# Kernel tuning notes

Hardware: AMD Instinct MI355X
Metric: run time of the kernel (lower is better)

## Reference

```python
"""Hybrid decoder layer (Griffin-style gated parallel merge): differential softmax attention (NoPE)
and chunked gated DeltaNet run side by side on the same RMS-normalised residual stream.
Hymba-style meta tokens are prepended and dropped at the end.

Inputs:  x (BATCH, SEQ, D_MODEL) float32, meta_tokens (N_META, D_MODEL), per-layer parameters
         stacked on a leading DEPTH axis, final_norm_w (D_MODEL,).
Output:  (BATCH, SEQ, D_MODEL).
"""
import math
import jax, jax.numpy as jnp
from jax import lax
import numpy as np

D_MODEL = 1024
BATCH = 2
SEQ = 8192
DEPTH = 1

N_META = 16
NORM_EPS = 1e-6
ATT_HEADS = 8
ATT_QK_DIM = 64
ATT_V_DIM = 2 * ATT_QK_DIM
ATT_QK_WIDTH = ATT_HEADS * 2 * ATT_QK_DIM
ATT_WIDTH = ATT_HEADS * ATT_V_DIM
Q_BLOCK = 128
DN_HEADS = 8
DN_K_DIM = 128
DN_V_DIM = 128
DN_KEY_WIDTH = DN_HEADS * DN_K_DIM
DN_WIDTH = DN_HEADS * DN_V_DIM
DN_CONV = 4
DN_CONV_CH = 2 * DN_KEY_WIDTH + DN_WIDTH
DN_CHUNK = 64
IN_SIZES = (ATT_QK_WIDTH, ATT_QK_WIDTH, ATT_WIDTH, ATT_WIDTH,
            DN_KEY_WIDTH, DN_KEY_WIDTH, DN_WIDTH, DN_WIDTH, DN_HEADS, DN_HEADS,
            D_MODEL, D_MODEL)
IN_DIM = sum(IN_SIZES)


def rms_norm(x, w):
    xf = x.astype(jnp.float32)
    y = xf * lax.rsqrt(jnp.mean(xf * xf, axis=-1, keepdims=True) + NORM_EPS)
    return (y * w.astype(jnp.float32)).astype(x.dtype)


def l2_normalize(x):
    xf = x.astype(jnp.float32)
    return (xf * lax.rsqrt(jnp.sum(xf * xf, axis=-1, keepdims=True) + 1e-6)).astype(x.dtype)


def causal_depthwise_conv(x, w):
    K, C = w.shape
    return lax.conv_general_dilated(x, w[:, None, :].astype(x.dtype), window_strides=(1,),
                                    padding=[(K - 1, 0)], dimension_numbers=('NWC', 'WIO', 'NWC'),
                                    feature_group_count=C)


def diff_attention(q, k, v, lam):
    B, L, H, _, dh = q.shape
    nb = -(-L // Q_BLOCK)
    lq = nb * Q_BLOCK
    qp = jnp.pad(q, ((0, 0), (0, lq - L), (0, 0), (0, 0), (0, 0)))
    qb = qp.reshape(B, nb, Q_BLOCK, H, 2, dh).transpose(1, 0, 2, 3, 4, 5)
    k_pos = jnp.arange(L)
    scale = dh ** -0.5

    def one_block(args):
        q_blk, start = args
        s = jnp.einsum('bqhmd,bkhmd->bhmqk', q_blk, k).astype(jnp.float32) * scale
        q_pos = start + jnp.arange(Q_BLOCK)
        causal = k_pos[None, :] <= q_pos[:, None]
        p = jax.nn.softmax(jnp.where(causal, s, -jnp.inf), axis=-1)
        pd = p[:, :, 0] - lam * p[:, :, 1]
        return jnp.einsum('bhqk,bkhd->bqhd', pd.astype(v.dtype), v)

    out = lax.map(one_block, (qb, jnp.arange(nb) * Q_BLOCK))
    return out.transpose(1, 0, 2, 3, 4).reshape(B, lq, H, -1)[:, :L]


def gated_delta_chunked(q, k, v, beta, g):
    B, Lp, H, dk = q.shape
    dv = v.shape[-1]
    n = Lp // DN_CHUNK

    def chunks(t):
        return t.reshape(B, n, DN_CHUNK, H, -1).transpose(0, 3, 1, 2, 4).astype(jnp.float32)

    q, k, v = chunks(q), chunks(k), chunks(v)
    beta = chunks(beta[..., None])[..., 0]
    gc = jnp.cumsum(chunks(g[..., None])[..., 0], axis=-1)
    incl = jnp.tril(jnp.ones((DN_CHUNK, DN_CHUNK), dtype=bool))
    strict = jnp.tril(jnp.ones((DN_CHUNK, DN_CHUNK), dtype=bool), -1)
    diff = gc[..., :, None] - gc[..., None, :]
    decay = jnp.where(incl, jnp.exp(jnp.where(incl, diff, 0.0)), 0.0)
    kb = k * beta[..., None]
    m = jnp.where(strict, jnp.einsum('bhnid,bhnjd->bhnij', kb, k) * decay, 0.0)
    eye = jnp.eye(DN_CHUNK, dtype=jnp.float32)
    t_inv = lax.linalg.triangular_solve(m + eye, jnp.broadcast_to(eye, m.shape), left_side=True,
                                        lower=True, unit_diagonal=True)
    u = jnp.einsum('bhnij,bhnjd->bhnid', t_inv, v * beta[..., None])
    w = jnp.einsum('bhnij,bhnjd->bhnid', t_inv, kb * jnp.exp(gc)[..., None])
    a_intra = jnp.einsum('bhnid,bhnjd->bhnij', q, k) * decay
    q_dec = q * jnp.exp(gc)[..., None]
    k_dec = k * jnp.exp(gc[..., -1:] - gc)[..., None]
    chunk_decay = jnp.exp(gc[..., -1])

    def step(state, inp):
        u_c, w_c, a_c, qd_c, kd_c, cd_c = inp
        v_new = u_c - jnp.einsum('bhcd,bhde->bhce', w_c, state)
        o_c = jnp.einsum('bhcd,bhde->bhce', qd_c, state) + jnp.einsum('bhij,bhje->bhie', a_c, v_new)
        state = state * cd_c[..., None, None] + jnp.einsum('bhcd,bhce->bhde', kd_c, v_new)
        return state, o_c

    xs = tuple(jnp.moveaxis(t, 2, 0) for t in (u, w, a_intra, q_dec, k_dec, chunk_decay))
    s0 = jnp.zeros((B, H, dk, dv), jnp.float32)
    _, o = lax.scan(step, s0, xs)
    return o.transpose(1, 0, 3, 2, 4).reshape(B, Lp, H, dv)


def hybrid_layer(h, layer_idx, norm_w, w_in, lambda_q1, lambda_k1, lambda_q2, lambda_k2,
                 attn_norm_w, conv_w, a_log, dt_bias, dn_norm_w, w_branch_attn, w_branch_delta, w_out):
    B, L, _ = h.shape
    hn = rms_norm(h, norm_w)
    proj = hn @ w_in.astype(h.dtype)
    offs = np.cumsum(IN_SIZES)[:-1].tolist()
    aq, ak, av, az, dq, dk, dv, dz, db, da, ga, gd = jnp.split(proj, offs, axis=-1)

    lam_init = 0.8 - 0.6 * math.exp(-0.3 * layer_idx)
    f32 = jnp.float32
    lam = (jnp.exp(jnp.sum(lambda_q1.astype(f32) * lambda_k1.astype(f32)))
           - jnp.exp(jnp.sum(lambda_q2.astype(f32) * lambda_k2.astype(f32))) + lam_init)
    qa = aq.reshape(B, L, ATT_HEADS, 2, ATT_QK_DIM)
    ka = ak.reshape(B, L, ATT_HEADS, 2, ATT_QK_DIM)
    va = av.reshape(B, L, ATT_HEADS, ATT_V_DIM)
    o_a = diff_attention(qa, ka, va, lam)
    o_a = (rms_norm(o_a, attn_norm_w) * (1.0 - lam_init)).reshape(B, L, ATT_WIDTH)
    y_a = (o_a * jax.nn.silu(az)) @ w_branch_attn.astype(h.dtype)

    qkv = jnp.concatenate([dq, dk, dv], axis=-1)
    qkv = jax.nn.silu(causal_depthwise_conv(qkv, conv_w))
    cq, ck, cv = jnp.split(qkv, [DN_KEY_WIDTH, 2 * DN_KEY_WIDTH], axis=-1)
    q = l2_normalize(cq.reshape(B, L, DN_HEADS, DN_K_DIM)) * (DN_K_DIM ** -0.5)
    k = l2_normalize(ck.reshape(B, L, DN_HEADS, DN_K_DIM))
    v = cv.reshape(B, L, DN_HEADS, DN_V_DIM)
    beta = jax.nn.sigmoid(db.astype(f32))
    g = -jnp.exp(a_log.astype(f32)) * jax.nn.softplus(da.astype(f32) + dt_bias.astype(f32))
    pad = (-N_META) % DN_CHUNK

    def pad_front(t):
        return jnp.pad(t, [(0, 0), (pad, 0)] + [(0, 0)] * (t.ndim - 2))

    o_d = gated_delta_chunked(pad_front(q), pad_front(k), pad_front(v), pad_front(beta), pad_front(g))
    o_d = rms_norm(o_d[:, pad:].astype(h.dtype), dn_norm_w).reshape(B, L, DN_WIDTH)
    y_d = (o_d * jax.nn.silu(dz)) @ w_branch_delta.astype(h.dtype)

    merged = jax.nn.sigmoid(ga) * y_a + jax.nn.sigmoid(gd) * y_d
    return merged @ w_out.astype(h.dtype)


def setup_inputs(seed: int = 0) -> dict:
    key = jax.random.key(seed)
    ks = jax.random.split(key, 20)
    nrm = jax.random.normal
    dt = jnp.exp(jax.random.uniform(ks[8], (DEPTH, DN_HEADS)) * (math.log(0.1) - math.log(0.001))
                 + math.log(0.001))
    return {
        'x': nrm(ks[0], (BATCH, SEQ, D_MODEL), jnp.float32),
        'meta_tokens': nrm(ks[1], (N_META, D_MODEL), jnp.float32),
        'norm_w': 1.0 + 0.02 * nrm(ks[2], (DEPTH, D_MODEL), jnp.float32),
        'w_in': nrm(ks[3], (DEPTH, D_MODEL, IN_DIM), jnp.float32) * D_MODEL ** -0.5,
        'lambda_q1': 0.1 * nrm(ks[4], (DEPTH, ATT_QK_DIM), jnp.float32),
        'lambda_k1': 0.1 * nrm(ks[5], (DEPTH, ATT_QK_DIM), jnp.float32),
        'lambda_q2': 0.1 * nrm(ks[6], (DEPTH, ATT_QK_DIM), jnp.float32),
        'lambda_k2': 0.1 * nrm(ks[7], (DEPTH, ATT_QK_DIM), jnp.float32),
        'attn_norm_w': 1.0 + 0.02 * nrm(ks[9], (DEPTH, ATT_V_DIM), jnp.float32),
        'conv_w': nrm(ks[10], (DEPTH, DN_CONV, DN_CONV_CH), jnp.float32) * DN_CONV ** -0.5,
        'a_log': jnp.log(jax.random.uniform(ks[11], (DEPTH, DN_HEADS), jnp.float32, 1.0, 16.0)),
        'dt_bias': dt + jnp.log(-jnp.expm1(-dt)),
        'dn_norm_w': 1.0 + 0.02 * nrm(ks[12], (DEPTH, DN_V_DIM), jnp.float32),
        'w_branch_attn': nrm(ks[13], (DEPTH, ATT_WIDTH, D_MODEL), jnp.float32) * ATT_WIDTH ** -0.5,
        'w_branch_delta': nrm(ks[14], (DEPTH, DN_WIDTH, D_MODEL), jnp.float32) * DN_WIDTH ** -0.5,
        'w_out': nrm(ks[15], (DEPTH, D_MODEL, D_MODEL), jnp.float32) * D_MODEL ** -0.5,
        'final_norm_w': 1.0 + 0.02 * nrm(ks[16], (D_MODEL,), jnp.float32),
    }


def reference(x, meta_tokens, norm_w, w_in, lambda_q1, lambda_k1, lambda_q2, lambda_k2,
              attn_norm_w, conv_w, a_log, dt_bias, dn_norm_w, w_branch_attn, w_branch_delta,
              w_out, final_norm_w):
    B = x.shape[0]
    meta = jnp.broadcast_to(meta_tokens[None].astype(x.dtype), (B, N_META, D_MODEL))
    h = jnp.concatenate([meta, x], axis=1)
    for l in range(DEPTH):
        h = h + hybrid_layer(h, l, norm_w[l], w_in[l], lambda_q1[l], lambda_k1[l], lambda_q2[l],
                             lambda_k2[l], attn_norm_w[l], conv_w[l], a_log[l], dt_bias[l],
                             dn_norm_w[l], w_branch_attn[l], w_branch_delta[l], w_out[l])
    return rms_norm(h, final_norm_w)[:, N_META:]
```

## Files before the change

### kernel.hip

```cpp
#include <hip/hip_runtime.h>
#include <hip/hip_cooperative_groups.h>
#include <stdint.h>
#include <stdio.h>
namespace cg = cooperative_groups;

typedef unsigned short u16;
typedef __attribute__((ext_vector_type(8))) short bf16x8;
typedef __attribute__((ext_vector_type(16))) float f32x16;
typedef __attribute__((ext_vector_type(4))) unsigned u32x4;

constexpr int SEQ = 8192, NMETA = 16, LTOK = 8208, DM = 1024, NTOK = 16416, NX = 16384;
constexpr int LPAD = 8256, NCH = 129, INDIM = 10256;
constexpr float QSCALE = 0.125f * 1.44269504088896f;

constexpr size_t OFF_AQ = 0;
constexpr size_t OFF_AK = 33619968;
constexpr size_t OFF_AVT = 67436544;
constexpr size_t OFF_DX = 101253120;
constexpr size_t OFF_HALO = 202702848;
constexpr size_t OFF_EXTRA = 207458304;
constexpr size_t OFF_W3 = 243388416;
constexpr size_t OFF_BETA = 249679872;
constexpr size_t OFF_G = 250208256;
constexpr size_t OFF_PSQ = 250736640;
constexpr size_t OFF_PSUM = 252850176;
constexpr size_t OFF_CTL = 253898752;
constexpr size_t WS_END = 253902848;
constexpr size_t OFF_BAR = OFF_CTL + 2048;
constexpr int SMEM_BYTES = 73728;
constexpr int P2_SPLIT = 24;

struct Params {
  const float* x; const float* meta; const float* norm_w; const float* w_in;
  const float* lq1; const float* lk1; const float* lq2; const float* lk2;
  const float* attn_norm_w; const float* conv_w; const float* a_log; const float* dt_bias;
  const float* dn_norm_w; const float* w_a; const float* w_d; const float* w_o; const float* final_w;
  float* out; unsigned char* ws;
};

typedef __bf16 bf16x2_t __attribute__((ext_vector_type(2)));
typedef float f32x2_t __attribute__((ext_vector_type(2)));
__device__ __forceinline__ unsigned cvtpk(float lo, float hi) { f32x2_t v = {lo, hi}; bf16x2_t b = __builtin_convertvector(v, bf16x2_t); return __builtin_bit_cast(unsigned, b); }
__device__ __forceinline__ u16 f2bf(float f) { return (u16)(cvtpk(f, 0.f) & 0xffffu); }
__device__ __forceinline__ float bf2f(u16 v) { return __uint_as_float(((unsigned)v) << 16); }
__device__ __forceinline__ float bflo(unsigned v) { return __uint_as_float(v << 16); }
__device__ __forceinline__ float bfhi(unsigned v) { return __uint_as_float(v & 0xffff0000u); }
__device__ __forceinline__ float sigmoidf_(float x) { return 1.f / (1.f + __expf(-x)); }
__device__ __forceinline__ float siluf_(float x) { return x / (1.f + __expf(-x)); }
__device__ __forceinline__ f32x16 mfma32(bf16x8 a, bf16x8 b, f32x16 c) { return __builtin_amdgcn_mfma_f32_32x32x16_bf16(a, b, c, 0, 0, 0); }
__device__ __forceinline__ float wave_sum(float v) {
#pragma unroll
  for (int o = 32; o > 0; o >>= 1) v += __shfl_xor(v, o);
  return v;
}

__device__ __forceinline__ int ltid() { int t = threadIdx.x; asm volatile("" : "+v"(t)); return t; }

__device__ __forceinline__ void lds_barrier() { asm volatile("s_waitcnt lgkmcnt(0)\n\ts_barrier" ::: "memory"); }

__device__ __forceinline__ void grid_barrier(unsigned* ctr, const unsigned k) {
  __syncthreads();
  if (threadIdx.x == 0) {
    __hip_atomic_fetch_add(ctr, 1u, __ATOMIC_RELEASE, __HIP_MEMORY_SCOPE_AGENT);
    const unsigned target = k * gridDim.x;
    while (__hip_atomic_load(ctr, __ATOMIC_RELAXED, __HIP_MEMORY_SCOPE_AGENT) < target) __builtin_amdgcn_s_sleep(1);
    __builtin_amdgcn_fence(__ATOMIC_ACQUIRE, "agent");
  }
  __syncthreads();
}

__device__ __forceinline__ bool tile_map(int i, int xcd, int MT, int NT, int& mt, int& nt) {
  int cm = (MT - xcd + 7) >> 3;
  int ag = i / (8 * NT);
  if (ag * 8 >= cm) return false;
  int gs = cm - ag * 8; if (gs > 8) gs = 8;
  int j = i - ag * 8 * NT;
  if (j >= gs * NT) return false;
  int al = j % gs; nt = j / gs;
  mt = xcd + 8 * (8 * ag + al);
  return true;
}

template <class ARowF, class KOffF>
__device__ __forceinline__ void gemm_kloop(f32x16 (&acc)[2][2], ARowF arow, KOffF koff, const u16* __restrict__ Bt, int m0, int n0, unsigned char* smem) {
  const int tid = ltid(), lane = tid & 63, wave = tid >> 6;
  const int wm = wave >> 1, wn = wave & 1;
  const int lr = tid >> 3, lc = tid & 7;
  const int l31 = lane & 31, hf = lane >> 5;
  u16* sA = (u16*)smem; u16* sB = sA + 2 * 128 * 72;
  const u16* pa0 = arow(m0 + lr) + lc * 8; const u16* pa1 = arow(m0 + lr + 32) + lc * 8;
  const u16* pa2 = arow(m0 + lr + 64) + lc * 8; const u16* pa3 = arow(m0 + lr + 96) + lc * 8;
  const u16* pb0 = Bt + (size_t)(n0 + lr) * 1024 + lc * 8;
  u32x4 ra0, ra1, ra2, ra3, rb0, rb1, rb2, rb3;
  {
    const size_t ko = koff(0);
    ra0 = *(const u32x4*)(pa0 + ko); ra1 = *(const u32x4*)(pa1 + ko); ra2 = *(const u32x4*)(pa2 + ko); ra3 = *(const u32x4*)(pa3 + ko);
    rb0 = *(const u32x4*)(pb0); rb1 = *(const u32x4*)(pb0 + 32 * 1024); rb2 = *(const u32x4*)(pb0 + 64 * 1024); rb3 = *(const u32x4*)(pb0 + 96 * 1024);
  }
  u16* wA0 = sA + lr * 72 + lc * 8; u16* wB0 = sB + lr * 72 + lc * 8;
  *(u32x4*)(wA0) = ra0; *(u32x4*)(wA0 + 32 * 72) = ra1; *(u32x4*)(wA0 + 64 * 72) = ra2; *(u32x4*)(wA0 + 96 * 72) = ra3;
  *(u32x4*)(wB0) = rb0; *(u32x4*)(wB0 + 32 * 72) = rb1; *(u32x4*)(wB0 + 64 * 72) = rb2; *(u32x4*)(wB0 + 96 * 72) = rb3;
  lds_barrier();
#pragma unroll 1
  for (int kt = 0; kt < 16; ++kt) {
    const int buf = kt & 1;
    if (kt + 1 < 16) {
      const size_t ko = koff((kt + 1) * 64); const int kb = (kt + 1) * 64;
      ra0 = *(const u32x4*)(pa0 + ko); ra1 = *(const u32x4*)(pa1 + ko); ra2 = *(const u32x4*)(pa2 + ko); ra3 = *(const u32x4*)(pa3 + ko);
      rb0 = *(const u32x4*)(pb0 + kb); rb1 = *(const u32x4*)(pb0 + 32 * 1024 + kb); rb2 = *(const u32x4*)(pb0 + 64 * 1024 + kb); rb3 = *(const u32x4*)(pb0 + 96 * 1024 + kb);
    }
    const u16* cA = sA + buf * 128 * 72 + (wm * 64 + l31) * 72 + hf * 8;
    const u16* cB = sB + buf * 128 * 72 + (wn * 64 + l31) * 72 + hf * 8;
#pragma unroll
// ... 107 lines not shown
        if (n < N) *(unsigned*)(Wt + (size_t)n * 1024 + kt * 64 + kk2) = cvtpk(tile[kk2 * 65 + jj], tile[(kk2 + 1) * 65 + jj]);
      }
      __syncthreads();
    } else {
      int mi = it - N_HN - N_TR;
      unsigned* ak = (unsigned*)(p.ws + OFF_AK); unsigned* avt = (unsigned*)(p.ws + OFF_AVT);
      for (int idx = mi * 256 + tid; idx < 2 * 48 * 512; idx += N_MISC * 256) {
        int b = idx / (48 * 512), r = idx - b * 48 * 512;
        ak[((size_t)b * LPAD + LTOK) * 512 + r] = 0u;
      }
      for (int idx = mi * 256 + tid; idx < 2048 * 24; idx += N_MISC * 256) {
        int row = idx / 24, c = idx - row * 24;
        avt[(size_t)row * (LPAD / 2) + LTOK / 2 + c] = 0u;
      }
      if (mi == 0) {
        int* ctl = (int*)(p.ws + OFF_CTL);
        if (tid < 16) ctl[tid] = 0;
        if (wave == 1) {
          float a = p.lq1[lane] * p.lk1[lane], c = p.lq2[lane] * p.lk2[lane];
          a = wave_sum(a); c = wave_sum(c);
          if (lane == 0) ((float*)ctl)[16] = __expf(a) - __expf(c) + 0.2f;
        }
      }
    }
  }
}

__device__ __forceinline__ void phase1(const Params& p, unsigned char* smem) {
  const u16* hn = (const u16*)p.out; const u16* wtin = hn + (size_t)NTOK * DM;
  u16* AQ = (u16*)(p.ws + OFF_AQ); u16* AK = (u16*)(p.ws + OFF_AK); u16* AVT = (u16*)(p.ws + OFF_AVT);
  u16* DX = (u16*)(p.ws + OFF_DX); u16* HALO = (u16*)(p.ws + OFF_HALO);
  float* BETA = (float*)(p.ws + OFF_BETA); float* GG = (float*)(p.ws + OFF_G);
  const int xcd = blockIdx.x & 7, lw = blockIdx.x >> 3, LW = (gridDim.x - xcd + 7) >> 3;
  for (int i = lw;; i += LW) {
    int mt, nt; if (!tile_map(i, xcd, 129, 49, mt, nt)) break;
    const int m0 = mt * 128;
    const int n0 = nt < 24 ? nt * 128 : (nt < 48 ? 4096 + (nt - 24) * 128 : 8192);
    f32x16 acc[2][2]; zero_acc(acc);
    gemm_kloop(acc, [&](int m) { int mm = m < NTOK ? m : NTOK - 1; return hn + (size_t)mm * DM; }, [](int k0) { return (size_t)k0; }, wtin, m0, n0, smem);
    if (nt < 8) {
      epilogue_rows(acc, m0, n0, smem, [&](int m, int n, float4 a, float4 b) {
        if (m < NTOK) {
          a.x *= QSCALE; a.y *= QSCALE; a.z *= QSCALE; a.w *= QSCALE; b.x *= QSCALE; b.y *= QSCALE; b.z *= QSCALE; b.w *= QSCALE;
          *(uint4*)(AQ + (size_t)m * 1024 + n) = pack8(a, b);
        }
      });
    } else if (nt < 16) {
      epilogue_rows(acc, m0, n0, smem, [&](int m, int n, float4 a, float4 b) {
        if (m < NTOK) { int bb = m / LTOK, pos = m - bb * LTOK; *(uint4*)(AK + ((size_t)bb * LPAD + pos) * 1024 + (n - 1024)) = pack8(a, b); }
      });
    } else if (nt < 24) {
      epilogue_cols(acc, m0, n0, smem, [&](int m, int n, float4 a, float4 b) {
        if (m < NTOK) { int bb = m / LTOK, pos = m - bb * LTOK; *(uint4*)(AVT + ((size_t)(bb * 1024 + (n - 2048))) * LPAD + pos) = pack8(a, b); }
      });
    } else if (nt < 48) {
      epilogue_rows(acc, m0, n0, smem, [&](int m, int n, float4 a, float4 b) {
        if (m < NTOK) {
          int nn = n - 4096; int which = nn >> 10; int h = (nn >> 7) & 7; int d = nn & 127;
          int bb = m / LTOK, pos = m - bb * LTOK; int pp = pos + 48; int c = pp >> 6, rr = pp & 63;
          size_t blk = ((size_t)((bb * 8 + h) * NCH + c)) * 3 + which;
          uint4 o = pack8(a, b);
          *(uint4*)(DX + blk * 8192 + rr * 128 + d) = o;
          if (rr >= 61) *(uint4*)(HALO + blk * 384 + (rr - 61) * 128 + d) = o;
        }
      });
    } else {
      epilogue_rows(acc, m0, n0, smem, [&](int m, int n, float4 a, float4 b) {
        if (m < NTOK && n < 8208) {
          int isg = n >= 8200;
          int bb = m / LTOK, pos = m - bb * LTOK;
          float v[8] = {a.x, a.y, a.z, a.w, b.x, b.y, b.z, b.w};
#pragma unroll
          for (int h = 0; h < 8; ++h) {
            size_t o = (size_t)(bb * 8 + h) * LPAD + pos + 48;
            if (!isg) BETA[o] = sigmoidf_(v[h]);
            else { float z = v[h] + p.dt_bias[h]; float sp = z > 20.f ? z : log1pf(__expf(z)); GG[o] = -__expf(p.a_log[h]) * sp; }
          }
        }
      });
    }
  }
}

__device__ __forceinline__ void phase2(const Params& p, unsigned char* smem, const int lo, const int hi, const int worker, const int nworkers) {
  u16* DX = (u16*)(p.ws + OFF_DX); const u16* HALO = (const u16*)(p.ws + OFF_HALO);
  const float* BETA = (const float*)(p.ws + OFF_BETA); const float* GG = (const float*)(p.ws + OFF_G);
  u16* TA = (u16*)(p.ws + OFF_EXTRA);
  float* sin = (float*)smem;
  u16* sq = (u16*)(smem + 34304);
  u16* sk = sq + 64 * 136;
  u16* svT = sq;
  float* sgc = (float*)(smem + 34304 + 34816);
  float* sbeta = sgc + 64;
  float* sM = (float*)smem;
  const int tid = ltid(), lane = tid & 63, wave = tid >> 6;
  const int l31 = lane & 31, hf = lane >> 5;
  for (int idx2 = lo + worker; idx2 < hi; idx2 += nworkers) {
    const int bh = idx2 & 15, c = idx2 >> 4; const int it = bh * NCH + c; const int h = bh & 7;
    if (wave == 0) {
      const bool pad = (c == 0 && lane < 48);
      float g = pad ? 0.f : GG[(size_t)bh * LPAD + c * 64 + lane];
      float be = pad ? 0.f : BETA[(size_t)bh * LPAD + c * 64 + lane];
#pragma unroll
      for (int o = 1; o < 64; o <<= 1) { float t = __shfl_up(g, o); if (lane >= o) g += t; }
      sgc[lane] = g; sbeta[lane] = be;
    }
    for (int wi = 0; wi < 3; ++wi) {
      const int which = wi == 0 ? 2 : wi - 1;
      u16* X = DX + ((size_t)it * 3 + which) * 8192;
      const u16* H = HALO + ((size_t)(it - 1) * 3 + which) * 384;
      {
        u32x4 ld[5];
#pragma unroll
        for (int i = 0; i < 5; ++i) {
          const int idx = tid + 256 * i; const int rr = idx >> 4, c8 = (idx & 15) * 8; const int r = rr - 3;
          const bool zero = (idx >= 67 * 16) || (c == 0 && r < 48);
          const u16* srcp = (r < 0) ? (H + rr * 128 + c8) : (X + r * 128 + c8);
          u32x4 z = {0u, 0u, 0u, 0u};
          ld[i] = zero ? z : *(const u32x4*)srcp;
        }
#pragma unroll
        for (int i = 0; i < 5; ++i) {
          const int idx = tid + 256 * i; const int rr = idx >> 4, c8 = (idx & 15) * 8;
          if (idx < 67 * 16) {
            float4 a = make_float4(bflo(ld[i].x), bfhi(ld[i].x), bflo(ld[i].y), bfhi(ld[i].y));
            float4 b = make_float4(bflo(ld[i].z), bfhi(ld[i].z), bflo(ld[i].w), bfhi(ld[i].w));
            *(float4*)(sin + rr * 128 + c8) = a; *(float4*)(sin + rr * 128 + c8 + 4) = b;
          }
        }
      }
      __syncthreads();
      const int d0 = 2 * lane; const int ch = which * 1024 + h * 128 + d0;
      float w0[4], w1[4];
#pragma unroll
      for (int j = 0; j < 4; ++j) { w0[j] = p.conv_w[j * 3072 + ch]; w1[j] = p.conv_w[j * 3072 + ch + 1]; }
      for (int rb = 0; rb < 4; ++rb) {
        float y0[4], y1[4];
#pragma unroll
        for (int u = 0; u < 4; ++u) {
          const int r = wave * 16 + rb * 4 + u;
          float a0 = 0.f, a1 = 0.f;
#pragma unroll
          for (int j = 0; j < 4; ++j) { float2 xv = *(const float2*)(sin + (r + j) * 128 + d0); a0 += w0[j] * xv.x; a1 += w1[j] * xv.y; }
          y0[u] = siluf_(a0); y1[u] = siluf_(a1);
        }
        if (which < 2) {
          float ss[4];
#pragma unroll
          for (int u = 0; u < 4; ++u) ss[u] = y0[u] * y0[u] + y1[u] * y1[u];
#pragma unroll
          for (int o = 32; o > 0; o >>= 1) {
#pragma unroll
            for (int u = 0; u < 4; ++u) ss[u] += __shfl_xor(ss[u], o);
          }
#pragma unroll
          for (int u = 0; u < 4; ++u) {
            const int r = wave * 16 + rb * 4 + u;
            const bool pad = (c == 0 && r < 48);
            float sc = rsqrtf(ss[u] + 1e-6f) * (which == 0 ? 0.08838834764831845f : 1.f);
            if (pad) sc = 0.f;
            unsigned pk = cvtpk(y0[u] * sc, y1[u] * sc);
            *(unsigned*)(X + r * 128 + d0) = pk;
            *(unsigned*)((which == 0 ? sq : sk) + r * 136 + d0) = pk;
          }
        } else {
#pragma unroll
// ... 4 lines not shown
            svT[d0 * 72 + r] = f2bf(y0[u] * be); svT[(d0 + 1) * 72 + r] = f2bf(y1[u] * be);
          }
        }
      }
      __syncthreads();
      if (which == 2) {
#pragma unroll
        for (int i = 0; i < 4; ++i) { int idx = tid + 256 * i; int e = idx >> 3, c8 = (idx & 7) * 8; *(uint4*)(X + e * 64 + c8) = *(const uint4*)(svT + e * 72 + c8); }
      }
    }
    const int ti = wave >> 1, tj = wave & 1;
    f32x16 kk, qk;
#pragma unroll
    for (int r = 0; r < 16; ++r) { kk[r] = 0.f; qk[r] = 0.f; }
#pragma unroll
    for (int s = 0; s < 8; ++s) {
      bf16x8 bj = *(const bf16x8*)(sk + (32 * tj + l31) * 136 + s * 16 + hf * 8);
      bf16x8 ak = *(const bf16x8*)(sk + (32 * ti + l31) * 136 + s * 16 + hf * 8);
      bf16x8 aq = *(const bf16x8*)(sq + (32 * ti + l31) * 136 + s * 16 + hf * 8);
      kk = mfma32(ak, bj, kk); qk = mfma32(aq, bj, qk);
    }
    __syncthreads();
    u16* Tg = TA + (size_t)it * 8704; u16* Ag = Tg + 4096; float* SCg = (float*)(Tg + 8192);
    {
      const int j = 32 * tj + l31; const float gcj = sgc[j];
#pragma unroll
      for (int r = 0; r < 16; ++r) {
        const int i = 32 * ti + 8 * (r >> 2) + 4 * hf + (r & 3);
        const float gci = sgc[i]; const float bi = sbeta[i];
        const float dec = __expf(gci - gcj);
        sM[i * 68 + j] = (j < i) ? bi * kk[r] * dec : 0.f;
        Ag[i * 64 + j] = f2bf((j <= i) ? qk[r] * dec : 0.f);
      }
    }
    __syncthreads();
    float* sTc = (float*)sq;
    if (wave == 0) {
      float* mycol = sTc + lane * 68;
#pragma unroll 1
      for (int blk = 0; blk < 4; ++blk) {
        const int r0 = blk * 16;
        float acc[16];
#pragma unroll
        for (int r = 0; r < 16; ++r) acc[r] = 0.f;
#pragma unroll 1
        for (int j = 0; j < r0; j += 4) {
          const float4 t4 = *(const float4*)(mycol + j);
#pragma unroll
          for (int r = 0; r < 16; ++r) {
            const float4 m4 = *(const float4*)(sM + (r0 + r) * 68 + j);
            acc[r] += (m4.x * t4.x + m4.y * t4.y) + (m4.z * t4.z + m4.w * t4.w);
          }
        }
        float tt[16];
#pragma unroll
        for (int r = 0; r < 16; ++r) {
          float s = acc[r];
#pragma unroll
          for (int q4 = 0; q4 < r; q4 += 4) {
            const float4 m4 = *(const float4*)(sM + (r0 + r) * 68 + r0 + q4);
            s += m4.x * tt[q4];
            if (q4 + 1 < r) s += m4.y * tt[q4 + 1];
            if (q4 + 2 < r) s += m4.z * tt[q4 + 2];
            if (q4 + 3 < r) s += m4.w * tt[q4 + 3];
          }
          tt[r] = ((r0 + r == lane) ? 1.f : 0.f) - s;
        }
#pragma unroll
        for (int r = 0; r < 16; r += 4) *(float4*)(mycol + r0 + r) = make_float4(tt[r], tt[r + 1], tt[r + 2], tt[r + 3]);
      }
    }
    __syncthreads();
#pragma unroll
    for (int i = 0; i < 2; ++i) {
      int idx = tid + 256 * i; int r = idx >> 3, c8 = (idx & 7) * 8; const float* s = sTc + c8 * 68 + r;
      uint4 o; o.x = cvtpk(s[0], s[68]); o.y = cvtpk(s[136], s[204]); o.z = cvtpk(s[272], s[340]); o.w = cvtpk(s[408], s[476]);
      *(uint4*)(Tg + r * 64 + c8) = o;
    }
    if (tid < 64) {
      float gc = sgc[tid], be = sbeta[tid]; float eg = __expf(gc);
      SCg[tid] = be; SCg[64 + tid] = be * eg; SCg[128 + tid] = eg; SCg[192 + tid] = __expf(sgc[63] - gc);
    }
    __syncthreads();
  }
}

__device__ __forceinline__ bf16x8 mk8(uint2 lo, uint2 hi) { u32x4 t = {lo.x, lo.y, hi.x, hi.y}; return __builtin_bit_cast(bf16x8, t); }

__device__ __forceinline__ void scan_chunked(const Params& p, unsigned char* smem, int bh, f32x16 (&S)[4], const int c_begin, const int c_end) {
  u16* DX = (u16*)(p.ws + OFF_DX); const u16* TA = (const u16*)(p.ws + OFF_EXTRA);
  const int tid = ltid(), lane = tid & 63, wave = tid >> 6;
  const int l31 = lane & 31, hf = lane >> 5;
  u16* sk = (u16*)smem;
  u16* sq = sk + 64 * 136;
  u16* sT = sq + 64 * 136;
  u16* sA = sT + 64 * 72;
  float* sSC = (float*)(sA + 64 * 72);
  u32x4 pk[4], pq[4], pT[2], pA[2]; uint2 pv[8]; float psc;
#pragma unroll 1
  for (int c = c_begin; c < c_end; ++c) {
    {
      const u16* Xq = DX + ((size_t)(bh * NCH + c) * 3) * 8192; const u16* Xk = Xq + 8192; const u16* Xv = Xk + 8192;
      const u16* Tg = TA + (size_t)(bh * NCH + c) * 8704; const u16* Ag = Tg + 4096;
#pragma unroll
      for (int i = 0; i < 4; ++i) { pk[i] = *(const u32x4*)(Xk + (tid + 256 * i) * 8); pq[i] = *(const u32x4*)(Xq + (tid + 256 * i) * 8); }
#pragma unroll
      for (int i = 0; i < 2; ++i) { pT[i] = *(const u32x4*)(Tg + (tid + 256 * i) * 8); pA[i] = *(const u32x4*)(Ag + (tid + 256 * i) * 8); }
      psc = ((const float*)(Tg + 8192))[tid];
#pragma unroll
      for (int i = 0; i < 8; ++i) pv[i] = *(const uint2*)(Xv + (wave * 32 + l31) * 64 + 32 * (i >> 2) + 8 * (i & 3) + 4 * hf);
    }
#pragma unroll
    for (int i = 0; i < 4; ++i) {
      int idx = tid + 256 * i; int row = idx >> 4, ch = idx & 15; const int po = (ch >> 1) * 16 + (ch & 1) * 4;
      u16* dk = sk + row * 136 + po; *(uint2*)dk = make_uint2(pk[i].x, pk[i].y); *(uint2*)(dk + 8) = make_uint2(pk[i].z, pk[i].w);
      u16* dq = sq + row * 136 + po; *(uint2*)dq = make_uint2(pq[i].x, pq[i].y); *(uint2*)(dq + 8) = make_uint2(pq[i].z, pq[i].w);
    }
#pragma unroll
    for (int i = 0; i < 2; ++i) {
      int idx = tid + 256 * i; int row = idx >> 3, ch = idx & 7; const int po = (ch >> 1) * 16 + (ch & 1) * 4;
      u16* dt = sT + row * 72 + po; *(uint2*)dt = make_uint2(pT[i].x, pT[i].y); *(uint2*)(dt + 8) = make_uint2(pT[i].z, pT[i].w);
      u16* da = sA + row * 72 + po; *(uint2*)da = make_uint2(pA[i].x, pA[i].y); *(uint2*)(da + 8) = make_uint2(pA[i].z, pA[i].w);
    }
    sSC[tid] = psc;
    lds_barrier();
    __builtin_amdgcn_sched_barrier(0);
    u32x4 yf[4];
    {
      f32x16 x0, x1;
#pragma unroll
      for (int r = 0; r < 16; ++r) { x0[r] = 0.f; x1[r] = 0.f; }
#pragma unroll
      for (int dt = 0; dt < 4; ++dt)
#pragma unroll
        for (int s = 0; s < 2; ++s) {
          u32x4 sb = {cvtpk(S[dt][8 * s + 0], S[dt][8 * s + 1]), cvtpk(S[dt][8 * s + 2], S[dt][8 * s + 3]), cvtpk(S[dt][8 * s + 4], S[dt][8 * s + 5]), cvtpk(S[dt][8 * s + 6], S[dt][8 * s + 7])};
          const bf16x8 k0f = *(const bf16x8*)(sk + (l31) * 136 + 32 * dt + 16 * s + 8 * hf);
          const bf16x8 k1f = *(const bf16x8*)(sk + (32 + l31) * 136 + 32 * dt + 16 * s + 8 * hf);
          x0 = mfma32(k0f, __builtin_bit_cast(bf16x8, sb), x0);
          x1 = mfma32(k1f, __builtin_bit_cast(bf16x8, sb), x1);
        }
#pragma unroll
      for (int g = 0; g < 4; ++g) {
        {
          float4 bg4 = *(const float4*)(sSC + 64 + 8 * g + 4 * hf);
          uint2 vb = pv[g];
          yf[(g >> 1)][(g & 1) * 2 + 0] = cvtpk(bflo(vb.x) - bg4.x * x0[4 * g + 0], bfhi(vb.x) - bg4.y * x0[4 * g + 1]);
          yf[(g >> 1)][(g & 1) * 2 + 1] = cvtpk(bflo(vb.y) - bg4.z * x0[4 * g + 2], bfhi(vb.y) - bg4.w * x0[4 * g + 3]);
        }
        {
          float4 bg4 = *(const float4*)(sSC + 64 + 32 + 8 * g + 4 * hf);
          uint2 vb = pv[4 + g];
          yf[2 + (g >> 1)][(g & 1) * 2 + 0] = cvtpk(bflo(vb.x) - bg4.x * x1[4 * g + 0], bfhi(vb.x) - bg4.y * x1[4 * g + 1]);
          yf[2 + (g >> 1)][(g & 1) * 2 + 1] = cvtpk(bflo(vb.y) - bg4.z * x1[4 * g + 2], bfhi(vb.y) - bg4.w * x1[4 * g + 3]);
        }
      }
    }
    __builtin_amdgcn_sched_barrier(0);
    u32x4 vnf[4];
    {
      f32x16 v0, v1;
#pragma unroll
      for (int r = 0; r < 16; ++r) { v0[r] = 0.f; v1[r] = 0.f; }
#pragma unroll
      for (int s = 0; s < 4; ++s) {
        const bf16x8 t0f = *(const bf16x8*)(sT + (l31) * 72 + 16 * s + 8 * hf);
        const bf16x8 t1f = *(const bf16x8*)(sT + (32 + l31) * 72 + 16 * s + 8 * hf);
        v0 = mfma32(t0f, __builtin_bit_cast(bf16x8, yf[s]), v0);
        v1 = mfma32(t1f, __builtin_bit_cast(bf16x8, yf[s]), v1);
      }
#pragma unroll
      for (int g = 0; g < 4; ++g) {
        vnf[(g >> 1)][(g & 1) * 2 + 0] = cvtpk(v0[4 * g + 0], v0[4 * g + 1]);
        vnf[(g >> 1)][(g & 1) * 2 + 1] = cvtpk(v0[4 * g + 2], v0[4 * g + 3]);
        vnf[2 + (g >> 1)][(g & 1) * 2 + 0] = cvtpk(v1[4 * g + 0], v1[4 * g + 1]);
        vnf[2 + (g >> 1)][(g & 1) * 2 + 1] = cvtpk(v1[4 * g + 2], v1[4 * g + 3]);
      }
    }
    __builtin_amdgcn_sched_barrier(0);
    u16* Oq = DX + ((size_t)(bh * NCH + c) * 3) * 8192;
    {
      f32x16 o0, o1;
#pragma unroll
// ... 148 lines not shown
    const float m_new = fmaxf(m_run, mx);
    const float alpha = __builtin_amdgcn_exp2f(m_run - m_new);
    float rsum = 0.f;
#pragma unroll
    for (int mt = 0; mt < 2; ++mt)
#pragma unroll
      for (int r = 0; r < 16; ++r) { float pv = __builtin_amdgcn_exp2f(st[mt][r] - m_new); st[mt][r] = pv; rsum += pv; }
    l_run = l_run * alpha + rsum; m_run = m_new;
#pragma unroll
    for (int d = 0; d < 4; ++d)
#pragma unroll
      for (int r = 0; r < 16; ++r) oacc[d][r] *= alpha;
#pragma unroll
    for (int s = 0; s < 4; ++s) {
      const int mt = s >> 1, ss = s & 1;
      u32x4 pt = {cvtpk(st[mt][8 * ss + 0], st[mt][8 * ss + 1]), cvtpk(st[mt][8 * ss + 2], st[mt][8 * ss + 3]),
                  cvtpk(st[mt][8 * ss + 4], st[mt][8 * ss + 5]), cvtpk(st[mt][8 * ss + 6], st[mt][8 * ss + 7])};
      bf16x8 pf = __builtin_bit_cast(bf16x8, pt);
#pragma unroll
      for (int d = 0; d < 4; ++d) {
        const bf16x8 vf = *(const bf16x8*)(bV + (d * 32 + l31) * 72 + mt * 32 + ss * 16 + hf * 8);
        oacc[d] = mfma32(vf, pf, oacc[d]);
      }
    }
  };
  gload(ak, av, 0); swrite(ak, av, 0); gload(bk, bv, 1);
  lds_barrier();
#pragma unroll 1
  for (int kt = 0; kt < ntiles; kt += 2) {
    if (kt + 2 < ntiles) gload(ak, av, kt + 2);
    compute(kt, 0);
    if (kt + 1 < ntiles) swrite(bk, bv, 1);
    lds_barrier();
    if (kt + 1 < ntiles) {
      if (kt + 3 < ntiles) gload(bk, bv, kt + 3);
      compute(kt + 1, 1);
      if (kt + 2 < ntiles) swrite(ak, av, 0);
      lds_barrier();
    }
  }
  const float l_tot = l_run + __shfl_xor(l_run, 32);
  const float inv = 1.f / l_tot;
#pragma unroll
  for (int d = 0; d < 4; ++d)
#pragma unroll
    for (int g = 0; g < 4; ++g) {
      float4 o4 = make_float4(oacc[d][4 * g] * inv, oacc[d][4 * g + 1] * inv, oacc[d][4 * g + 2] * inv, oacc[d][4 * g + 3] * inv);
      *(float4*)(sO + ((map * 64 + r0 + l31) * 132 + d * 32 + 8 * g + 4 * hf)) = o4;
    }
  __syncthreads();
  {
    const int q = tid >> 2, qq = tid & 3;
    const float4* o0 = (const float4*)(sO + (q * 132 + qq * 32)); const float4* o1 = (const float4*)(sO + ((64 + q) * 132 + qq * 32));
    float ss = 0.f;
#pragma unroll
    for (int i = 0; i < 8; ++i) {
      float4 a = o0[i], c = o1[i];
      float dx = a.x - lam * c.x, dy = a.y - lam * c.y, dz = a.z - lam * c.z, dw = a.w - lam * c.w;
      ss += dx * dx + dy * dy + dz * dz + dw * dw;
    }
    ss += __shfl_xor(ss, 1); ss += __shfl_xor(ss, 2);
    const float rsn = rsqrtf(ss * (1.f / 128.f) + 1e-6f) * 0.8f;
    const float4* nw = (const float4*)(p.attn_norm_w + qq * 32);
    uint4* dst = (uint4*)(AQ + (size_t)(b * LTOK + NMETA + t0 + q) * 1024 + h * 128 + qq * 32);
#pragma unroll
    for (int i = 0; i < 4; ++i) {
      float4 a0 = o0[2 * i], c0 = o1[2 * i], a1 = o0[2 * i + 1], c1 = o1[2 * i + 1];
      float4 w0 = nw[2 * i], w1 = nw[2 * i + 1];
      uint4 o;
      o.x = cvtpk((a0.x - lam * c0.x) * rsn * w0.x, (a0.y - lam * c0.y) * rsn * w0.y);
      o.y = cvtpk((a0.z - lam * c0.z) * rsn * w0.z, (a0.w - lam * c0.w) * rsn * w0.w);
      o.z = cvtpk((a1.x - lam * c1.x) * rsn * w1.x, (a1.y - lam * c1.y) * rsn * w1.y);
      o.w = cvtpk((a1.z - lam * c1.z) * rsn * w1.z, (a1.w - lam * c1.w) * rsn * w1.w);
      dst[i] = o;
    }
  }
  __syncthreads();
}

__device__ __forceinline__ void phase3(const Params& p, unsigned char* smem, unsigned* bar) {
  __shared__ int s_item;
  const int tid = ltid();
  const bool is_scan = (blockIdx.x < 16);
  float* ssave = (float*)(p.ws + OFF_PSQ) + ((size_t)blockIdx.x * 256 + tid) * 64;
  if (is_scan) {
    f32x16 S[4];
#pragma unroll
    for (int d = 0; d < 4; ++d)
#pragma unroll
      for (int r = 0; r < 16; ++r) S[d][r] = 0.f;
    scan_chunked(p, smem, blockIdx.x, S, 0, P2_SPLIT);
#pragma unroll
    for (int d = 0; d < 4; ++d)
#pragma unroll
      for (int r = 0; r < 16; r += 4) *(float4*)(ssave + d * 16 + r) = make_float4(S[d][r], S[d][r + 1], S[d][r + 2], S[d][r + 3]);
  } else {
    phase2(p, smem, P2_SPLIT * 16, NCH * 16, blockIdx.x - 16, gridDim.x - 16);
  }
  grid_barrier(bar, 3);
  if (is_scan) {
    f32x16 S[4];
#pragma unroll
    for (int d = 0; d < 4; ++d)
#pragma unroll
      for (int r = 0; r < 16; r += 4) { float4 v = *(const float4*)(ssave + d * 16 + r); S[d][r] = v.x; S[d][r + 1] = v.y; S[d][r + 2] = v.z; S[d][r + 3] = v.w; }
    scan_chunked(p, smem, blockIdx.x, S, P2_SPLIT, NCH);
  }
  int* cnt = (int*)(p.ws + OFF_CTL);
  const float lam = ((const float*)(p.ws + OFF_CTL))[16];
  const int myq = blockIdx.x & 7;
  for (int qq = 0; qq < 8; ++qq) {
    const int q = (myq + qq) & 7;
    while (true) {
      if (tid == 0) s_item = atomicAdd(&cnt[q], 1);
      __syncthreads();
      const int idx = s_item;
      __syncthreads();
      if (idx >= 256) break;
      attn_item(p, smem, idx & 1, q, 127 - (idx >> 1), lam);
    }
  }
}

__device__ __forceinline__ int tokrow_of(int m) { int b = m >> 13; return b * LTOK + NMETA + (m & 8191); }

__device__ __forceinline__ void phase4(const Params& p, unsigned char* smem) {
  const u16* hn = (const u16*)p.out; const u16* wtin = hn + (size_t)NTOK * DM;
  u16* AQ = (u16*)(p.ws + OFF_AQ); u16* DX = (u16*)(p.ws + OFF_DX);
  u16* SGA = (u16*)(p.ws + OFF_AK); u16* SGD = (u16*)(p.ws + OFF_AVT);
  const int xcd = blockIdx.x & 7, lw = blockIdx.x >> 3, LW = (gridDim.x - xcd + 7) >> 3;
  for (int i = lw;; i += LW) {
    int mt, nt; if (!tile_map(i, xcd, 128, 32, mt, nt)) break;
    const int m0 = mt * 128;
    const int n0 = nt < 8 ? 3072 + nt * 128 : (nt < 16 ? 7168 + (nt - 8) * 128 : 8208 + (nt - 16) * 128);
    f32x16 acc[2][2]; zero_acc(acc);
    gemm_kloop(acc, [&](int m) { return hn + (size_t)tokrow_of(m) * DM; }, [](int k0) { return (size_t)k0; }, wtin, m0, n0, smem);
    if (nt < 8) {
      epilogue_rows(acc, m0, n0, smem, [&](int m, int n, float4 a, float4 b) {
        uint4* ptr = (uint4*)(AQ + (size_t)tokrow_of(m) * 1024 + (n - 3072));
        uint4 o = *ptr;
        a.x = bflo(o.x) * siluf_(a.x); a.y = bfhi(o.x) * siluf_(a.y); a.z = bflo(o.y) * siluf_(a.z); a.w = bfhi(o.y) * siluf_(a.w);
        b.x = bflo(o.z) * siluf_(b.x); b.y = bfhi(o.z) * siluf_(b.y); b.z = bflo(o.w) * siluf_(b.z); b.w = bfhi(o.w) * siluf_(b.w);
        *ptr = pack8(a, b);
      });
    } else if (nt < 16) {
      epilogue_rows(acc, m0, n0, smem, [&](int m, int n, float4 a, float4 b) {
        int col = n - 7168; int h = col >> 7, d = col & 127;
        int bb = m >> 13, t = m & 8191; int bh = bb * 8 + h; int pp = t + 64;
        uint4* ptr = (uint4*)(DX + (((size_t)(bh * NCH + (pp >> 6))) * 3) * 8192 + (pp & 63) * 128 + d);
        uint4 o = *ptr;
        float o0 = bflo(o.x), o1 = bfhi(o.x), o2 = bflo(o.y), o3 = bfhi(o.y), o4 = bflo(o.z), o5 = bfhi(o.z), o6 = bflo(o.w), o7 = bfhi(o.w);
        float sq = o0 * o0 + o1 * o1 + o2 * o2 + o3 * o3 + o4 * o4 + o5 * o5 + o6 * o6 + o7 * o7;
        sq += __shfl_xor(sq, 1); sq += __shfl_xor(sq, 2); sq += __shfl_xor(sq, 4); sq += __shfl_xor(sq, 8);
        float rs = rsqrtf(sq * (1.f / 128.f) + 1e-6f);
        float4 w0 = *(const float4*)(p.dn_norm_w + d), w1 = *(const float4*)(p.dn_norm_w + d + 4);
        a.x = o0 * rs * w0.x * siluf_(a.x); a.y = o1 * rs * w0.y * siluf_(a.y); a.z = o2 * rs * w0.z * siluf_(a.z); a.w = o3 * rs * w0.w * siluf_(a.w);
        b.x = o4 * rs * w1.x * siluf_(b.x); b.y = o5 * rs * w1.y * siluf_(b.y); b.z = o6 * rs * w1.z * siluf_(b.z); b.w = o7 * rs * w1.w * siluf_(b.w);
        *ptr = pack8(a, b);
      });
    } else {
      epilogue_rows(acc, m0, n0, smem, [&](int m, int n, float4 a, float4 b) {
        int col = n - 8208; u16* dst = col < 1024 ? SGA + col : SGD + (col - 1024);
        a.x = sigmoidf_(a.x); a.y = sigmoidf_(a.y); a.z = sigmoidf_(a.z); a.w = sigmoidf_(a.w);
        b.x = sigmoidf_(b.x); b.y = sigmoidf_(b.y); b.z = sigmoidf_(b.z); b.w = sigmoidf_(b.w);
        *(uint4*)(dst + (size_t)m * 1024) = pack8(a, b);
      });
    }
  }
}

__device__ __forceinline__ void phase5(const Params& p, unsigned char* smem) {
  const u16* AQ = (const u16*)(p.ws + OFF_AQ); const u16* DX = (const u16*)(p.ws + OFF_DX);
  const u16* SGA = (const u16*)(p.ws + OFF_AK); const u16* SGD = (const u16*)(p.ws + OFF_AVT);
  const u16* wat = (const u16*)(p.ws + OFF_W3); const u16* wdt = wat + 1024 * 1024;
  u16* MERGED = (u16*)(p.ws + OFF_EXTRA);
  const int xcd = blockIdx.x & 7, lw = blockIdx.x >> 3, LW = (gridDim.x - xcd + 7) >> 3;
  for (int i = lw;; i += LW) {
    int mt, nt; if (!tile_map(i, xcd, 128, 8, mt, nt)) break;
    const int m0 = mt * 128, n0 = nt * 128;
    f32x16 acc[2][2]; zero_acc(acc);
    gemm_kloop(acc, [&](int m) { return AQ + (size_t)tokrow_of(m) * 1024; }, [](int k0) { return (size_t)k0; }, wat, m0, n0, smem);
    epilogue_rows(acc, m0, n0, smem, [&](int m, int n, float4 a, float4 b) {
      uint4 g = *(const uint4*)(SGA + (size_t)m * 1024 + n);
      a.x *= bflo(g.x); a.y *= bfhi(g.x); a.z *= bflo(g.y); a.w *= bfhi(g.y); b.x *= bflo(g.z); b.y *= bfhi(g.z); b.z *= bflo(g.w); b.w *= bfhi(g.w);
      *(uint4*)(MERGED + (size_t)m * 1024 + n) = pack8(a, b);
    });
  }
  for (int i = lw;; i += LW) {
    int mt, nt; if (!tile_map(i, xcd, 128, 8, mt, nt)) break;
    const int m0 = mt * 128, n0 = nt * 128;
    f32x16 acc[2][2]; zero_acc(acc);
    gemm_kloop(acc, [&](int m) {
      int bb = m >> 13, t = m & 8191; int pp = t + 64;
      return DX + (((size_t)((bb * 8) * NCH + (pp >> 6))) * 3) * 8192 + (pp & 63) * 128;
    }, [](int k0) { return (size_t)(k0 >> 7) * ((size_t)NCH * 3 * 8192) + (size_t)(k0 & 127); }, wdt, m0, n0, smem);
    epilogue_rows(acc, m0, n0, smem, [&](int m, int n, float4 a, float4 b) {
      uint4 g = *(const uint4*)(SGD + (size_t)m * 1024 + n);
      uint4* ptr = (uint4*)(MERGED + (size_t)m * 1024 + n);
      uint4 o = *ptr;
      a.x = bflo(o.x) + a.x * bflo(g.x); a.y = bfhi(o.x) + a.y * bfhi(g.x); a.z = bflo(o.y) + a.z * bflo(g.y); a.w = bfhi(o.y) + a.w * bfhi(g.y);
      b.x = bflo(o.z) + b.x * bflo(g.z); b.y = bfhi(o.z) + b.y * bfhi(g.z); b.z = bflo(o.w) + b.z * bflo(g.w); b.w = bfhi(o.w) + b.w * bfhi(g.w);
      *ptr = pack8(a, b);
    });
  }
}

__device__ __forceinline__ void phase6(const Params& p, unsigned char* smem) {
  const u16* MERGED = (const u16*)(p.ws + OFF_EXTRA);
  const u16* wot = (const u16*)(p.ws + OFF_W3) + 2 * 1024 * 1024;
  float* PSUM = (float*)(p.ws + OFF_PSUM);
  const int xcd = blockIdx.x & 7, lw = blockIdx.x >> 3, LW = (gridDim.x - xcd + 7) >> 3;
  for (int i = lw;; i += LW) {
    int mt, nt; if (!tile_map(i, xcd, 128, 8, mt, nt)) break;
    const int m0 = mt * 128, n0 = nt * 128;
    f32x16 acc[2][2]; zero_acc(acc);
    gemm_kloop(acc, [&](int m) { return MERGED + (size_t)m * 1024; }, [](int k0) { return (size_t)k0; }, wot, m0, n0, smem);
    epilogue_rows(acc, m0, n0, smem, [&](int m, int n, float4 a, float4 b) {
      const float4* xp = (const float4*)(p.x + (size_t)m * 1024 + n);
      float4 x0 = xp[0], x1 = xp[1];
      a.x += x0.x; a.y += x0.y; a.z += x0.z; a.w += x0.w; b.x += x1.x; b.y += x1.y; b.z += x1.z; b.w += x1.w;
      float4* op = (float4*)(p.out + (size_t)m * 1024 + n);
      op[0] = a; op[1] = b;
      float sq = a.x * a.x + a.y * a.y + a.z * a.z + a.w * a.w + b.x * b.x + b.y * b.y + b.z * b.z + b.w * b.w;
      sq += __shfl_xor(sq, 1); sq += __shfl_xor(sq, 2); sq += __shfl_xor(sq, 4); sq += __shfl_xor(sq, 8);
      if ((ltid() & 15) == 0) PSUM[(size_t)nt * NX + m] = sq;
    });
  }
}

__device__ __forceinline__ void phase7(const Params& p) {
  const float* PSUM = (const float*)(p.ws + OFF_PSUM);
  const int tid__ = ltid(); const int lane = tid__ & 63, wave = tid__ >> 6;
  for (int it = blockIdx.x; it < NX / 4; it += gridDim.x) {
    int row = it * 4 + wave;
    float tot = 0.f;
#pragma unroll
    for (int j = 0; j < 8; ++j) tot += PSUM[(size_t)j * NX + row];
    float rs = rsqrtf(tot * (1.f / 1024.f) + 1e-6f);
    float4* o = (float4*)(p.out + (size_t)row * 1024);
#pragma unroll
    for (int i = 0; i < 4; ++i) {
      float4 v = o[lane + 64 * i]; float4 w = ((const float4*)p.final_w)[lane + 64 * i];
      v.x *= rs * w.x; v.y *= rs * w.y; v.z *= rs * w.z; v.w *= rs * w.w;
      o[lane + 64 * i] = v;
    }
  }
}

__global__ void __launch_bounds__(256, 2) mega(Params p) {
  extern __shared__ __attribute__((aligned(16))) unsigned char smem[];
  cg::grid_group grid = cg::this_grid();
  unsigned* bar = (unsigned*)(p.ws + OFF_BAR);
  phase0(p, smem); grid.sync();
  phase1(p, smem); grid_barrier(bar, 1);
  phase2(p, smem, 0, P2_SPLIT * 16, blockIdx.x, gridDim.x); grid_barrier(bar, 2);
  phase3(p, smem, bar); grid_barrier(bar, 4);
  phase4(p, smem); grid_barrier(bar, 5);
  phase5(p, smem); grid_barrier(bar, 6);
  phase6(p, smem); grid_barrier(bar, 7);
  phase7(p);
}

extern "C" void kernel_launch(void* const* d_in, const int* in_sizes, int n_in, void* d_out, int out_size, void* d_ws, size_t ws_size, hipStream_t stream) {
  static int grid_blocks = 0;
  if (!grid_blocks) {
    int dev = 0, cus = 0, per_cu = 0;
    hipGetDevice(&dev);
    hipDeviceGetAttribute(&cus, hipDeviceAttributeMultiprocessorCount, dev);
    hipFuncSetAttribute((const void*)mega, hipFuncAttributeMaxDynamicSharedMemorySize, SMEM_BYTES);
    hipOccupancyMaxActiveBlocksPerMultiprocessor(&per_cu, (const void*)mega, 256, SMEM_BYTES);
    if (per_cu < 1) per_cu = 1;
    if (per_cu > 2) per_cu = 2;
    grid_blocks = cus * per_cu;
    if (ws_size < WS_END) fprintf(stderr, "workspace too small: %zu < %zu\n", ws_size, (size_t)WS_END);
  }
  Params p{};
  p.x = (const float*)d_in[0]; p.meta = (const float*)d_in[1]; p.norm_w = (const float*)d_in[2]; p.w_in = (const float*)d_in[3];
  p.lq1 = (const float*)d_in[4]; p.lk1 = (const float*)d_in[5]; p.lq2 = (const float*)d_in[6]; p.lk2 = (const float*)d_in[7];
  p.attn_norm_w = (const float*)d_in[8]; p.conv_w = (const float*)d_in[9]; p.a_log = (const float*)d_in[10]; p.dt_bias = (const float*)d_in[11];
  p.dn_norm_w = (const float*)d_in[12]; p.w_a = (const float*)d_in[13]; p.w_d = (const float*)d_in[14]; p.w_o = (const float*)d_in[15]; p.final_w = (const float*)d_in[16];
  p.out = (float*)d_out; p.ws = (unsigned char*)d_ws;
  hipMemsetAsync((unsigned char*)d_ws + OFF_BAR, 0, 64, stream);
  void* args[] = {&p};
  hipError_t e = hipLaunchCooperativeKernel((const void*)mega, dim3(grid_blocks), dim3(256), args, SMEM_BYTES, stream);
  if (e != hipSuccess) fprintf(stderr, "cooperative launch failed: %s (grid %d)\n", hipGetErrorString(e), grid_blocks);
}
```

Measured before the change: 1.879 ms.

## Replace phase2/scan grid barrier with per-chunk-group flags for producer-consumer overlap

Before, the first P2_SPLIT chunks of the DeltaNet prep phase ran on all blocks, followed by a grid barrier, then the scan started while the other blocks prepared the rest. Now the scan blocks start immediately, and the prep blocks signal per-head, per-8-chunk counters that the scan polls before each group. This removes a grid barrier and the save/restore of scan state, so the scan overlaps fully with the prep. In exchange the scan may stall on flags early on, since only the non-scan blocks produce data, and the memset grows to clear the counters.

```diff
diff --git a/kernel.hip b/kernel.hip
--- a/kernel.hip
+++ b/kernel.hip
@@ -28,7 +28,7 @@
 constexpr size_t WS_END = 253902848;
 constexpr size_t OFF_BAR = OFF_CTL + 2048;
 constexpr int SMEM_BYTES = 73728;
-constexpr int P2_SPLIT = 24;
+constexpr int P2_SPLIT = 0;
 
 struct Params {
   const float* x; const float* meta; const float* norm_w; const float* w_in;
@@ -302,6 +302,7 @@
   }
 }
 
+template <bool SIGNAL>
 __device__ __forceinline__ void phase2(const Params& p, unsigned char* smem, const int lo, const int hi, const int worker, const int nworkers) {
   u16* DX = (u16*)(p.ws + OFF_DX); const u16* HALO = (const u16*)(p.ws + OFF_HALO);
   const float* BETA = (const float*)(p.ws + OFF_BETA); const float* GG = (const float*)(p.ws + OFF_G);
@@ -472,6 +473,8 @@
       SCg[tid] = be; SCg[64 + tid] = be * eg; SCg[128 + tid] = eg; SCg[192 + tid] = __expf(sgc[63] - gc);
     }
     __syncthreads();
+    if (SIGNAL && tid == 0)
+      __hip_atomic_fetch_add((unsigned*)(p.ws + OFF_BAR) + 16 + bh * 17 + (c >> 3), 1u, __ATOMIC_RELEASE, __HIP_MEMORY_SCOPE_AGENT);
   }
 }
 
@@ -489,6 +492,15 @@
   u32x4 pk[4], pq[4], pT[2], pA[2]; uint2 pv[8]; float psc;
 #pragma unroll 1
   for (int c = c_begin; c < c_end; ++c) {
+    if (c >= P2_SPLIT && (c & 7) == 0) {
+      const unsigned need = (c == 128) ? 1u : 8u;
+      if (tid == 0) {
+        const unsigned* f = (const unsigned*)(p.ws + OFF_BAR) + 16 + bh * 17 + (c >> 3);
+        while (__hip_atomic_load(f, __ATOMIC_RELAXED, __HIP_MEMORY_SCOPE_AGENT) < need) __builtin_amdgcn_s_sleep(2);
+        __builtin_amdgcn_fence(__ATOMIC_ACQUIRE, "agent");
+      }
+      __syncthreads();
+    }
     {
       const u16* Xq = DX + ((size_t)(bh * NCH + c) * 3) * 8192; const u16* Xk = Xq + 8192; const u16* Xv = Xk + 8192;
       const u16* Tg = TA + (size_t)(bh * NCH + c) * 8704; const u16* Ag = Tg + 4096;
@@ -803,29 +815,15 @@
   __shared__ int s_item;
   const int tid = ltid();
   const bool is_scan = (blockIdx.x < 16);
-  float* ssave = (float*)(p.ws + OFF_PSQ) + ((size_t)blockIdx.x * 256 + tid) * 64;
   if (is_scan) {
     f32x16 S[4];
 #pragma unroll
     for (int d = 0; d < 4; ++d)
 #pragma unroll
       for (int r = 0; r < 16; ++r) S[d][r] = 0.f;
-    scan_chunked(p, smem, blockIdx.x, S, 0, P2_SPLIT);
-#pragma unroll
-    for (int d = 0; d < 4; ++d)
-#pragma unroll
-      for (int r = 0; r < 16; r += 4) *(float4*)(ssave + d * 16 + r) = make_float4(S[d][r], S[d][r + 1], S[d][r + 2], S[d][r + 3]);
+    scan_chunked(p, smem, blockIdx.x, S, 0, NCH);
   } else {
-    phase2(p, smem, P2_SPLIT * 16, NCH * 16, blockIdx.x - 16, gridDim.x - 16);
-  }
-  grid_barrier(bar, 3);
-  if (is_scan) {
-    f32x16 S[4];
-#pragma unroll
-    for (int d = 0; d < 4; ++d)
-#pragma unroll
-      for (int r = 0; r < 16; r += 4) { float4 v = *(const float4*)(ssave + d * 16 + r); S[d][r] = v.x; S[d][r + 1] = v.y; S[d][r + 2] = v.z; S[d][r + 3] = v.w; }
-    scan_chunked(p, smem, blockIdx.x, S, P2_SPLIT, NCH);
+    phase2<true>(p, smem, P2_SPLIT * 16, NCH * 16, blockIdx.x - 16, gridDim.x - 16);
   }
   int* cnt = (int*)(p.ws + OFF_CTL);
   const float lam = ((const float*)(p.ws + OFF_CTL))[16];
@@ -973,12 +971,13 @@
   cg::grid_group grid = cg::this_grid();
   unsigned* bar = (unsigned*)(p.ws + OFF_BAR);
   phase0(p, smem); grid.sync();
-  phase1(p, smem); grid_barrier(bar, 1);
-  phase2(p, smem, 0, P2_SPLIT * 16, blockIdx.x, gridDim.x); grid_barrier(bar, 2);
-  phase3(p, smem, bar); grid_barrier(bar, 4);
-  phase4(p, smem); grid_barrier(bar, 5);
-  phase5(p, smem); grid_barrier(bar, 6);
-  phase6(p, smem); grid_barrier(bar, 7);
+  unsigned bk = 0;
+  phase1(p, smem); grid_barrier(bar, ++bk);
+  if (P2_SPLIT > 0) { phase2<false>(p, smem, 0, P2_SPLIT * 16, blockIdx.x, gridDim.x); grid_barrier(bar, ++bk); }
+  phase3(p, smem, bar); grid_barrier(bar, ++bk);
+  phase4(p, smem); grid_barrier(bar, ++bk);
+  phase5(p, smem); grid_barrier(bar, ++bk);
+  phase6(p, smem); grid_barrier(bar, ++bk);
   phase7(p);
 }
 
@@ -1001,7 +1000,7 @@
   p.attn_norm_w = (const float*)d_in[8]; p.conv_w = (const float*)d_in[9]; p.a_log = (const float*)d_in[10]; p.dt_bias = (const float*)d_in[11];
   p.dn_norm_w = (const float*)d_in[12]; p.w_a = (const float*)d_in[13]; p.w_d = (const float*)d_in[14]; p.w_o = (const float*)d_in[15]; p.final_w = (const float*)d_in[16];
   p.out = (float*)d_out; p.ws = (unsigned char*)d_ws;
-  hipMemsetAsync((unsigned char*)d_ws + OFF_BAR, 0, 64, stream);
+  hipMemsetAsync((unsigned char*)d_ws + OFF_BAR, 0, 2048, stream);
   void* args[] = {&p};
   hipError_t e = hipLaunchCooperativeKernel((const void*)mega, dim3(grid_blocks), dim3(256), args, SMEM_BYTES, stream);
   if (e != hipSuccess) fprintf(stderr, "cooperative launch failed: %s (grid %d)\n", hipGetErrorString(e), grid_blocks);
```

After: 1.853 ms (median of 2 runs). About the same (-1.4%).
